# Kernel tuning notes

Hardware: AMD Instinct MI355X
Metric: run time of the kernel (lower is better)

The kernel has to match this reference:

```python
import math
import jax, jax.numpy as jnp
from jax import lax
import numpy as np

D_MODEL = 1024
BATCH = 32
SEQ = 2048
DEPTH = 2

HEAD_DIM = 64
A_HEADS = 6
IDX_HEADS = 8
IDX_DIM = 64
A_TOPK_MAX = 256
A_Q_BLOCK = 128
B_SLOTS = 4
B_PATTERNS = ((128, 1), (512, 4), (2048, 16))
B_GROUPS = 3
B_PAD = 2048
B_Q_BLOCK = 64
C_HEADS = 6
C_BLOCK = 256
C_TOPK = 3
C_Q_CHUNK = 32
N_BUCKETS = 32
MAX_DISTANCE = 2048
N_BIAS_HEADS = A_HEADS + B_GROUPS * B_SLOTS + C_HEADS
D_FF = 4 * D_MODEL
PLE_DIM = 256
N_BRANCH = 3
ALPHA = (2 * DEPTH) ** 0.25
BETA = (8 * DEPTH) ** -0.25
LN_EPS = 1e-5
NEG = -1e30

IN_WIDTHS = (
    A_HEADS * HEAD_DIM, HEAD_DIM, HEAD_DIM,
    IDX_HEADS * IDX_DIM, IDX_DIM, IDX_HEADS,
    B_GROUPS * B_SLOTS * HEAD_DIM, B_SLOTS * HEAD_DIM, B_SLOTS * HEAD_DIM,
    C_HEADS * HEAD_DIM, C_HEADS * HEAD_DIM, C_HEADS * HEAD_DIM,
)
D_IN = sum(IN_WIDTHS)
SPLIT_POINTS = tuple(int(c) for c in np.cumsum(IN_WIDTHS)[:-1])


def layer_norm(x, g, b):
    xf = x.astype(jnp.float32)
    mu = jnp.mean(xf, axis=-1, keepdims=True)
    var = jnp.mean(jnp.square(xf - mu), axis=-1, keepdims=True)
    return ((xf - mu) * lax.rsqrt(var + LN_EPS) * g + b).astype(x.dtype)


def rel_bucket(dist):
    n = jnp.maximum(dist, 0)
    max_exact = N_BUCKETS // 2
    nf = jnp.maximum(n, 1).astype(jnp.float32)
    large = max_exact + (jnp.log(nf / max_exact) / math.log(MAX_DISTANCE / max_exact)
                         * (N_BUCKETS - max_exact)).astype(jnp.int32)
    large = jnp.minimum(large, N_BUCKETS - 1)
    return jnp.where(n < max_exact, n, large)


def masked_softmax(logits, mask):
    return jax.nn.softmax(jnp.where(mask, logits.astype(jnp.float32), NEG), axis=-1)


def dsa_mixer(q, k, v, iq, ik, iw, bias_tab):
    bsz, s_len = q.shape[0], q.shape[1]
    topk = min(A_TOPK_MAX, s_len // 4)
    scale = HEAD_DIM ** -0.5
    iscale = IDX_DIM ** -0.5
    kpos = jnp.arange(s_len)
    qloc = jnp.arange(A_Q_BLOCK)

    def block(t0):
        qb = lax.dynamic_slice_in_dim(q, t0, A_Q_BLOCK, axis=1)
        iqb = lax.dynamic_slice_in_dim(iq, t0, A_Q_BLOCK, axis=1)
        iwb = lax.dynamic_slice_in_dim(iw, t0, A_Q_BLOCK, axis=1)
        tpos = t0 + qloc
        sc = jnp.einsum('bqhd,bsd->bqhs', iqb, ik) * iscale
        index = jnp.einsum('bqh,bqhs->bqs', iwb, jax.nn.relu(sc)).astype(jnp.float32)
        causal = kpos[None, :] <= tpos[:, None]
        index = jnp.where(causal[None], index, -jnp.inf)
        _, sel = lax.top_k(index, topk)
        ksel = jax.vmap(lambda kb, ib: kb[ib])(k, sel)
        vsel = jax.vmap(lambda vb, ib: vb[ib])(v, sel)
        dist = tpos[None, :, None] - sel
        bias = jnp.moveaxis(bias_tab[rel_bucket(dist)], -1, 2)
        logits = jnp.einsum('bqhd,bqkd->bqhk', qb, ksel).astype(jnp.float32) * scale + bias
        probs = masked_softmax(logits, (dist >= 0)[:, :, None, :])
        return jnp.einsum('bqhk,bqkd->bqhd', probs.astype(v.dtype), vsel)

    starts = jnp.arange(s_len // A_Q_BLOCK) * A_Q_BLOCK
    out = lax.map(block, starts)
    return jnp.moveaxis(out, 0, 1).reshape(bsz, s_len, A_HEADS * HEAD_DIM)


def dilated_mixer(q, k, v, bias_tab):
    bsz, s_len = q.shape[0], q.shape[1]
    scale = HEAD_DIM ** -0.5
    kp = jnp.pad(k, ((0, 0), (B_PAD, 0), (0, 0), (0, 0)))
    vp = jnp.pad(v, ((0, 0), (B_PAD, 0), (0, 0), (0, 0)))
    qloc = jnp.arange(B_Q_BLOCK)

    def block(t0):
        qb = lax.dynamic_slice_in_dim(q, t0, B_Q_BLOCK, axis=1)
        tpos = t0 + qloc
        maxes, denoms, outs = [], [], []
        for g, (win, dil) in enumerate(B_PATTERNS):
            offs = jnp.arange(win // dil + 1) * dil
            kc = lax.dynamic_slice_in_dim(kp, t0 + B_PAD - win, B_Q_BLOCK + win, axis=1)
            vc = lax.dynamic_slice_in_dim(vp, t0 + B_PAD - win, B_Q_BLOCK + win, axis=1)
            lidx = qloc[:, None] + win - offs[None, :]
            kg = kc[:, lidx]
            vg = vc[:, lidx]
            bias = bias_tab[rel_bucket(offs), g * B_SLOTS:(g + 1) * B_SLOTS].T
            logits = jnp.einsum('bqhd,bqjhd->bqhj', qb[:, :, g], kg).astype(jnp.float32) * scale + bias
            valid = (tpos[:, None] - offs[None, :]) >= 0
            logits = jnp.where(valid[None, :, None, :], logits, NEG)
            m = jnp.max(logits, axis=-1, keepdims=True)
            e = jnp.exp(logits - m)
            den = jnp.sum(e, axis=-1, keepdims=True)
            outs.append(jnp.einsum('bqhj,bqjhd->bqhd', (e / den).astype(v.dtype), vg))
            maxes.append(m)
            denoms.append(den)
        m_all = jnp.stack(maxes)
        wts = jnp.stack(denoms) * jnp.exp(m_all - jnp.max(m_all, axis=0, keepdims=True))
        wts = wts / jnp.sum(wts, axis=0, keepdims=True)
        return jnp.sum(wts.astype(v.dtype) * jnp.stack(outs), axis=0)

    starts = jnp.arange(s_len // B_Q_BLOCK) * B_Q_BLOCK
    out = lax.map(block, starts)
    return jnp.moveaxis(out, 0, 1).reshape(bsz, s_len, B_SLOTS * HEAD_DIM)


def moba_mixer(q, k, v, bias_tab):
    bsz, s_len, n_h, dh = q.shape
    scale = dh ** -0.5
    nblk = -(-s_len // C_BLOCK)
    pad = nblk * C_BLOCK - s_len
    kp = jnp.pad(k, ((0, 0), (0, pad), (0, 0), (0, 0)))
    vp = jnp.pad(v, ((0, 0), (0, pad), (0, 0), (0, 0)))
    kb = kp.reshape(bsz, nblk, C_BLOCK, n_h, dh)
    k_mean = jnp.mean(kb, axis=2)
    kbh = jnp.moveaxis(kb, 3, 1)
    vbh = jnp.moveaxis(vp.reshape(bsz, nblk, C_BLOCK, n_h, dh), 3, 1)
    ntop = min(C_TOPK, nblk)
    bi = jnp.arange(bsz)[:, None, None, None]
    hi = jnp.arange(n_h)[None, None, :, None]
    tab_h = bias_tab.T
    kin = jnp.arange(C_BLOCK)
    qloc = jnp.arange(C_Q_CHUNK)

    def chunk(t0):
        qc = lax.dynamic_slice_in_dim(q, t0, C_Q_CHUNK, axis=1)
        tpos = t0 + qloc
        cur = t0 // C_BLOCK
        gate = jnp.einsum('bqhd,bnhd->bqhn', qc, k_mean).astype(jnp.float32)
        gate = jnp.where(jnp.arange(nblk) < cur, gate, -jnp.inf)
        _, sel = lax.top_k(gate, ntop)
        ksel = kbh[bi, hi, sel]
        vsel = vbh[bi, hi, sel]
        dist_sel = tpos[None, :, None, None, None] - (sel[..., None] * C_BLOCK + kin)
        bias_sel = tab_h[hi[..., None], rel_bucket(dist_sel)]
        l_sel = jnp.einsum('bqhd,bqhnkd->bqhnk', qc, ksel).astype(jnp.float32) * scale + bias_sel
        valid_sel = jnp.broadcast_to((sel < cur)[..., None], l_sel.shape)
        kown = lax.dynamic_slice_in_dim(kp, cur * C_BLOCK, C_BLOCK, axis=1)
        vown = lax.dynamic_slice_in_dim(vp, cur * C_BLOCK, C_BLOCK, axis=1)
        dist_own = tpos[:, None] - (cur * C_BLOCK + kin)[None, :]
        bias_own = jnp.moveaxis(bias_tab[rel_bucket(dist_own)], -1, 1)[None]
        l_own = jnp.einsum('bqhd,bkhd->bqhk', qc, kown).astype(jnp.float32) * scale + bias_own
        valid_own = jnp.broadcast_to((dist_own >= 0)[None, :, None, :], l_own.shape)
        n_sel = ntop * C_BLOCK
        logits = jnp.concatenate([l_sel.reshape(bsz, C_Q_CHUNK, n_h, n_sel), l_own], axis=-1)
        mask = jnp.concatenate([valid_sel.reshape(bsz, C_Q_CHUNK, n_h, n_sel), valid_own], axis=-1)
        probs = masked_softmax(logits, mask).astype(v.dtype)
        p_sel = probs[..., :n_sel].reshape(bsz, C_Q_CHUNK, n_h, ntop, C_BLOCK)
        p_own = probs[..., n_sel:]
        return (jnp.einsum('bqhnk,bqhnkd->bqhd', p_sel, vsel)
                + jnp.einsum('bqhk,bkhd->bqhd', p_own, vown))

    starts = jnp.arange(s_len // C_Q_CHUNK) * C_Q_CHUNK
    out = lax.map(chunk, starts)
    return jnp.moveaxis(out, 0, 1).reshape(bsz, s_len, n_h * dh)


def setup_inputs(seed: int = 0) -> dict:
    key = jax.random.key(seed)
    ks = jax.random.split(key, 20)

    def nrm(k, shape, fan_in, gain=1.0):
        return jax.random.normal(k, shape, jnp.float32) * (gain * fan_in ** -0.5)

    def small(k, shape, s=0.02):
        return jax.random.normal(k, shape, jnp.float32) * s

    a_w = A_HEADS * HEAD_DIM
    b_w = B_SLOTS * HEAD_DIM
    c_w = C_HEADS * HEAD_DIM
    return {
        "x": jax.random.normal(ks[0], (BATCH, SEQ, D_MODEL), jnp.float32),
        "p": jax.random.normal(ks[1], (DEPTH, BATCH, SEQ, PLE_DIM), jnp.float32),
        "w_in": nrm(ks[2], (DEPTH, D_MODEL, D_IN), D_MODEL),
        "w_gate": nrm(ks[3], (DEPTH, D_MODEL, N_BRANCH * D_MODEL), D_MODEL),
        "w_br_a": nrm(ks[4], (DEPTH, a_w, D_MODEL), a_w, BETA),
        "w_br_b": nrm(ks[5], (DEPTH, b_w, D_MODEL), b_w, BETA),
        "w_br_c": nrm(ks[6], (DEPTH, c_w, D_MODEL), c_w, BETA),
        "w_out": nrm(ks[7], (DEPTH, D_MODEL, D_MODEL), D_MODEL, BETA),
        "ln1_g": 1.0 + small(ks[8], (DEPTH, D_MODEL)),
        "ln1_b": small(ks[9], (DEPTH, D_MODEL)),
        "w_up": nrm(ks[10], (DEPTH, D_MODEL, D_FF), D_MODEL, BETA),
        "w_down": nrm(ks[11], (DEPTH, D_FF, D_MODEL), D_FF, BETA),
        "w_ple_gate": nrm(ks[12], (DEPTH, D_MODEL, D_MODEL), D_MODEL),
        "w_ple": nrm(ks[13], (DEPTH, PLE_DIM, D_MODEL), PLE_DIM, BETA),
        "ln2_g": 1.0 + small(ks[14], (DEPTH, D_MODEL)),
        "ln2_b": small(ks[15], (DEPTH, D_MODEL)),
        "rel_bias": small(ks[16], (N_BUCKETS, N_BIAS_HEADS), 0.1),
    }


def reference(x, p, w_in, w_gate, w_br_a, w_br_b, w_br_c, w_out, ln1_g, ln1_b,
              w_up, w_down, w_ple_gate, w_ple, ln2_g, ln2_b, rel_bias):
    bsz, s_len, _ = x.shape
    bias_a = rel_bias[:, :A_HEADS]
    bias_b = rel_bias[:, A_HEADS:A_HEADS + B_GROUPS * B_SLOTS]
    bias_c = rel_bias[:, A_HEADS + B_GROUPS * B_SLOTS:]
    for i in range(DEPTH):
        proj = x @ w_in[i]
        aq, ak, av, iq, ik, iw, bq, bk, bv, cq, ck, cv = jnp.split(proj, SPLIT_POINTS, axis=-1)
        o_a = dsa_mixer(aq.reshape(bsz, s_len, A_HEADS, HEAD_DIM), ak, av,
                        iq.reshape(bsz, s_len, IDX_HEADS, IDX_DIM), ik, iw, bias_a)
        o_b = dilated_mixer(bq.reshape(bsz, s_len, B_GROUPS, B_SLOTS, HEAD_DIM),
                            bk.reshape(bsz, s_len, B_SLOTS, HEAD_DIM),
                            bv.reshape(bsz, s_len, B_SLOTS, HEAD_DIM), bias_b)
        o_c = moba_mixer(cq.reshape(bsz, s_len, C_HEADS, HEAD_DIM),
                         ck.reshape(bsz, s_len, C_HEADS, HEAD_DIM),
                         cv.reshape(bsz, s_len, C_HEADS, HEAD_DIM), bias_c)
        gates = jax.nn.sigmoid(x @ w_gate[i]).reshape(bsz, s_len, N_BRANCH, D_MODEL)
        merged = (gates[:, :, 0] * (o_a @ w_br_a[i])
                  + gates[:, :, 1] * (o_b @ w_br_b[i])
                  + gates[:, :, 2] * (o_c @ w_br_c[i]))
        x = layer_norm(ALPHA * x + merged @ w_out[i], ln1_g[i], ln1_b[i])
        h = jnp.square(jax.nn.relu(x @ w_up[i])) @ w_down[i]
        ple = jax.nn.sigmoid(x @ w_ple_gate[i]) * (p[i] @ w_ple[i])
        x = layer_norm(ALPHA * x + h + ple, ln2_g[i], ln2_b[i])
    return x
```

## Files before the change

### kernel.hip

```cpp
#include <hip/hip_runtime.h>
#include <hip/hip_cooperative_groups.h>
#include <cstdio>
namespace cg = cooperative_groups;

#define LAS __attribute__((address_space(3)))
#define DI __device__ __forceinline__
typedef unsigned short bf16_t;
typedef short bf16x8 __attribute__((ext_vector_type(8)));
typedef float f32x2 __attribute__((ext_vector_type(2)));
typedef float f32x4 __attribute__((ext_vector_type(4)));
typedef float f32x16 __attribute__((ext_vector_type(16)));
typedef unsigned u32x2 __attribute__((ext_vector_type(2)));
typedef unsigned u32x4 __attribute__((ext_vector_type(4)));
typedef __bf16 bf2_t __attribute__((ext_vector_type(2)));

constexpr int MTOK = 65536, SEQ = 2048, DM = 1024, NB = 32, DFF = 4096, PLE = 256;
constexpr int RM_LD = 2816;
constexpr int C_AQ = 0, C_AK = 384, C_IQ = 448, C_IK = 960, C_BQ = 1024, C_BK = 1792, C_CQ = 2048, C_CK = 2432;
constexpr int T_ROWS = 768;
constexpr int R_AV = 0, R_BV = 64, R_CV = 320, R_IW = 704;
constexpr int NWIN = 3584;
constexpr float ALPHA = 1.41421356237309515f;
constexpr float LOG2E = 1.44269504088896341f;
constexpr float SC2 = 0.125f * LOG2E;
constexpr float NEGF = -1e30f;
constexpr int LDS_BYTES = 131072;

constexpr size_t WO_IN = 0;
constexpr size_t WO_G = WO_IN + (size_t)NWIN * 1024;
constexpr size_t WO_BA = WO_G + (size_t)3072 * 1024;
constexpr size_t WO_BB = WO_BA + (size_t)1024 * 384;
constexpr size_t WO_BC = WO_BB + (size_t)1024 * 256;
constexpr size_t WO_OUT = WO_BC + (size_t)1024 * 384;
constexpr size_t WO_UP = WO_OUT + (size_t)1024 * 1024;
constexpr size_t WO_DN = WO_UP + (size_t)4096 * 1024;
constexpr size_t WO_PG = WO_DN + (size_t)1024 * 4096;
constexpr size_t WO_PL = WO_PG + (size_t)1024 * 1024;
constexpr size_t W_LAYER = WO_PL + (size_t)1024 * 256;

constexpr size_t WS_WB = 0;
constexpr size_t WS_LUT = WS_WB + 2 * W_LAYER * 2;
constexpr size_t WS_KMEAN = WS_LUT + (size_t)24 * 2048 * 4;
constexpr size_t WS_MASK = WS_KMEAN + (size_t)32 * 6 * 8 * 64 * 4;
constexpr size_t WS_XB = WS_MASK + (size_t)MTOK * 64 * 4;
constexpr size_t WS_PB = WS_XB + (size_t)MTOK * 1024 * 2;
constexpr size_t WS_OABC = WS_PB + (size_t)2 * MTOK * 256 * 2;
constexpr size_t WS_R1 = WS_OABC + (size_t)MTOK * 1024 * 2;
constexpr size_t WS_END = WS_R1 + (size_t)MTOK * 4096 * 2;

struct Args {
    const float* in[17];
    float* out;
    unsigned char* ws;
    int ph_lo, ph_hi;
};

DI unsigned short f2bf(float f) { unsigned u = __float_as_uint(f); u += 0x7FFFu + ((u >> 16) & 1u); return (unsigned short)(u >> 16); }
DI unsigned pk2(float lo, float hi) { f32x2 v = {lo, hi}; bf2_t b = __builtin_convertvector(v, bf2_t); return __builtin_bit_cast(unsigned, b); }
DI float bf_lo(unsigned w) { return __uint_as_float(w << 16); }
DI float bf_hi(unsigned w) { return __uint_as_float(w & 0xFFFF0000u); }
DI float bf2f(bf16_t b) { return __uint_as_float(((unsigned)b) << 16); }
DI float sigmoidf_(float x) { return __builtin_amdgcn_rcpf(1.0f + __expf(-x)); }
#define MFMA32(a, b, c) __builtin_amdgcn_mfma_f32_32x32x16_bf16((a), (b), (c), 0, 0, 0)

namespace pg8 {
constexpr int BM = 256, BK = 64, HALF = 128, HTB = HALF * BK * 2, NXCD = 8, WGM = 8;
DI int lds_byte(int r, int c) { const int st = (r >> 4) * 2 + (c >> 5), rr = r & 15, cc = c & 31, ob = rr * 64 + cc * 2; return st * 1024 + (ob ^ (((ob >> 9) & 1) << 5)); }
DI void stage_rc(int b, int& R, int& C) { const int st = b / 1024, sb = b % 1024, swz = sb ^ (((sb >> 9) & 1) << 5); R = (st >> 1) * 16 + swz / 64; C = (st & 1) * 32 + (swz % 64) / 2; }
DI int perm32(int rho) { const int n = rho >> 4, i = rho & 15; return 8 * (i >> 2) + 4 * n + (i & 3); }

struct Unit { int pm, pn; };
struct Gemm { const bf16_t* A; const bf16_t* Bt; int lda, ldb, K; };

struct StaticOrder {
    int nM, nN, nwg, G, c;
    DI void init(int nM_, int nN_, int G_, int c_) { nM = nM_; nN = nN_; nwg = nM * nN; G = G_; c = c_; }
    DI bool next(int i, Unit& u) const {
        const long L = (long)i * G + c; if (L >= nwg) return false;
        int wgid = (int)L; { const int q = nwg / NXCD, r = nwg % NXCD, xcd = wgid % NXCD, off = wgid / NXCD; wgid = (xcd < r ? xcd * (q + 1) : r * (q + 1) + (xcd - r) * q) + off; }
        const int nig = WGM * nN, gid = wgid / nig, fm = gid * WGM, gsz = (nM - fm) < WGM ? (nM - fm) : WGM;
        u.pm = fm + ((wgid % nig) % gsz); u.pn = (wgid % nig) / gsz; return true;
    }
};
struct Order3 {
    StaticOrder base;
    DI bool next(int i, Unit& u) const { Unit v; if (!base.next(i / 3, v)) return false; u.pm = v.pm; u.pn = (i % 3) * 4 + v.pn; return true; }
};

template <int ACT  > struct EpiBf16 {
    static constexpr bool PERM = true;
    bf16_t* O; int ldc;
    DI void operator()(const f32x4 (&acc)[2][2][4][2], const Unit& u, int wr, int wc, int fr, int fq) const {
        const int row0 = u.pm * BM + wr * 64 + fr, col0 = u.pn * BM + wc * 32 + 8 * fq;
#pragma unroll
        for (int ai = 0; ai < 2; ++ai)
#pragma unroll
            for (int m = 0; m < 4; ++m) { bf16_t* rowp = O + (size_t)(row0 + ai * HALF + m * 16) * ldc + col0;
#pragma unroll
                for (int bj = 0; bj < 2; ++bj) { f32x4 v0 = acc[ai][bj][m][0], v1 = acc[ai][bj][m][1];
                    if (ACT == 1) {
#pragma unroll
                        for (int j = 0; j < 4; ++j) { float a = fmaxf(v0[j], 0.f), b = fmaxf(v1[j], 0.f); v0[j] = a * a; v1[j] = b * b; } }
                    u32x4 w; w.x = pk2(v0[0], v0[1]); w.y = pk2(v0[2], v0[3]); w.z = pk2(v1[0], v1[1]); w.w = pk2(v1[2], v1[3]);
                    *(u32x4*)(rowp + bj * HALF) = w; } }
    }
};
struct EpiGate {
    static constexpr bool PERM = true;
    const bf16_t* obr; bf16_t* mg;
    DI void operator()(const f32x4 (&acc)[2][2][4][2], const Unit& u, int wr, int wc, int fr, int fq) const {
        const int b = u.pn >> 2, colt = (u.pn & 3) * BM;
        const int row0 = u.pm * BM + wr * 64 + fr, col0 = colt + wc * 32 + 8 * fq;
#pragma unroll
        for (int ai = 0; ai < 2; ++ai)
#pragma unroll
            for (int m = 0; m < 4; ++m) { const size_t row = (size_t)(row0 + ai * HALF + m * 16);
#pragma unroll
                for (int bj = 0; bj < 2; ++bj) { const f32x4 v0 = acc[ai][bj][m][0], v1 = acc[ai][bj][m][1];
                    const u32x4 ob = *(const u32x4*)(obr + row * 3072 + b * 1024 + col0 + bj * HALF);
                    bf16_t* mp = mg + row * 1024 + col0 + bj * HALF;
                    float r[8];
                    r[0] = sigmoidf_(v0[0]) * bf_lo(ob.x); r[1] = sigmoidf_(v0[1]) * bf_hi(ob.x); r[2] = sigmoidf_(v0[2]) * bf_lo(ob.y); r[3] = sigmoidf_(v0[3]) * bf_hi(ob.y);
                    r[4] = sigmoidf_(v1[0]) * bf_lo(ob.z); r[5] = sigmoidf_(v1[1]) * bf_hi(ob.z); r[6] = sigmoidf_(v1[2]) * bf_lo(ob.w); r[7] = sigmoidf_(v1[3]) * bf_hi(ob.w);
                    if (b > 0) { const u32x4 pm_ = *(const u32x4*)mp;
                        r[0] += bf_lo(pm_.x); r[1] += bf_hi(pm_.x); r[2] += bf_lo(pm_.y); r[3] += bf_hi(pm_.y); r[4] += bf_lo(pm_.z); r[5] += bf_hi(pm_.z); r[6] += bf_lo(pm_.w); r[7] += bf_hi(pm_.w); }
                    u32x4 w; w.x = pk2(r[0], r[1]); w.y = pk2(r[2], r[3]); w.z = pk2(r[4], r[5]); w.w = pk2(r[6], r[7]);
                    *(u32x4*)mp = w; } }
    }
};
struct EpiT1 {
    static constexpr bool PERM = true;
    bf16_t* T;
    DI void operator()(const f32x4 (&acc)[2][2][4][2], const Unit& u, int wr, int wc, int fr, int fq) const {
        const int row0 = u.pm * BM + wr * 64 + fr, col0 = u.pn * BM + wc * 32 + 8 * fq;
#pragma unroll
        for (int ai = 0; ai < 2; ++ai)
#pragma unroll
            for (int m = 0; m < 4; ++m) { const size_t row = (size_t)(row0 + ai * HALF + m * 16);
#pragma unroll
                for (int bj = 0; bj < 2; ++bj) { const f32x4 v0 = acc[ai][bj][m][0], v1 = acc[ai][bj][m][1];
                    bf16_t* tp = T + row * 1024 + col0 + bj * HALF;
                    const u32x4 ob = *(const u32x4*)tp;
                    float r[8];
                    r[0] = sigmoidf_(v0[0]) * bf_lo(ob.x); r[1] = sigmoidf_(v0[1]) * bf_hi(ob.x); r[2] = sigmoidf_(v0[2]) * bf_lo(ob.y); r[3] = sigmoidf_(v0[3]) * bf_hi(ob.y);
                    r[4] = sigmoidf_(v1[0]) * bf_lo(ob.z); r[5] = sigmoidf_(v1[1]) * bf_hi(ob.z); r[6] = sigmoidf_(v1[2]) * bf_lo(ob.w); r[7] = sigmoidf_(v1[3]) * bf_hi(ob.w);
                    u32x4 w; w.x = pk2(r[0], r[1]); w.y = pk2(r[2], r[3]); w.z = pk2(r[4], r[5]); w.w = pk2(r[6], r[7]);
                    *(u32x4*)tp = w; } }
    }
};
template <bool HAS_T> struct EpiRes {
    static constexpr bool PERM = false;
    const float* xin; float* y; const bf16_t* T;
    DI void operator()(const f32x4 (&acc)[2][2][4][2], const Unit& u, int wr, int wc, int fr, int fq) const {
        const int row0 = u.pm * BM + wr * 64 + fr, col0 = u.pn * BM + wc * 32 + 4 * fq;
#pragma unroll
        for (int ai = 0; ai < 2; ++ai)
#pragma unroll
            for (int m = 0; m < 4; ++m) { const size_t ro = (size_t)(row0 + ai * HALF + m * 16) * 1024 + col0;
#pragma unroll
                for (int bj = 0; bj < 2; ++bj)
#pragma unroll
                    for (int n = 0; n < 2; ++n) { const size_t o = ro + bj * HALF + n * 16;
                        const f32x4 xv = *(const f32x4*)(xin + o); f32x4 r = acc[ai][bj][m][n] + xv * ALPHA;
                        if (HAS_T) { const u32x2 tv = *(const u32x2*)(T + o); r[0] += bf_lo(tv.x); r[1] += bf_hi(tv.x); r[2] += bf_lo(tv.y); r[3] += bf_hi(tv.y); }
                        *(f32x4*)(y + o) = r; } }
    }
};

template <class Epi, class Sched>
DI void gemm_phase(LAS unsigned char* lds, const Gemm g, const Sched& S, const Epi& E, const int tid) {
    const int wid = __builtin_amdgcn_readfirstlane(tid >> 6), lane = tid & 63, wr = wid >> 2, wc = wid & 3, fr = lane & 15, fq = lane >> 4;
    const int K = g.K, nt = K / BK;
    unsigned voffA[2], voffB[2];
#pragma unroll
    for (int i = 0; i < 2; ++i) { int R, C; stage_rc(tid * 16 + i * 8192, R, C); const int Rb = Epi::PERM ? ((R & ~31) + perm32(R & 31)) : R;
        voffA[i] = (unsigned)(R * g.lda + C) * 2u; voffB[i] = (unsigned)(Rb * g.ldb + C) * 2u; }
    const size_t kstep = (size_t)(BK * 2);
    const size_t hstepA = (size_t)HALF * g.lda * 2, hstepB = (size_t)HALF * g.ldb * 2;
    const size_t tstepA = 2 * hstepA, tstepB = 2 * hstepB;
    const unsigned ldsw = (unsigned)wid * 1024u;
    const int aoff = lds_byte(wr * 64 + fr, fq * 8), boff = lds_byte(wc * 32 + fr, fq * 8);
#define PG8_SA(b, h) (((b) * 2 + (h)) * HTB)
#define PG8_SB(b, h) ((4 + (b) * 2 + (h)) * HTB)
#define PG8_STAGE(bufoff, gbase, voff) do { _Pragma("unroll") for (int _i = 0; _i < 2; ++_i) \
        __builtin_amdgcn_global_load_lds((const unsigned*)((const char*)(gbase) + (voff)[_i]), (LAS unsigned*)(lds + (bufoff) + ldsw + _i * 8192), 16, 0, 0); } while (0)
#define PG8_LDA(dst, b, h) do { _Pragma("unroll") for (int m = 0; m < 4; ++m) _Pragma("unroll") for (int k = 0; k < 2; ++k) dst[m][k] = *(const LAS bf16x8*)(lds + PG8_SA(b, h) + aoff + m * 2048 + k * 1024); } while (0)
#define PG8_LDB(dst, b, h) do { _Pragma("unroll") for (int n = 0; n < 2; ++n) _Pragma("unroll") for (int k = 0; k < 2; ++k) dst[n][k] = *(const LAS bf16x8*)(lds + PG8_SB(b, h) + boff + n * 2048 + k * 1024); } while (0)
#define PG8_MMA(ai, bj, At, Bt) do { __builtin_amdgcn_s_setprio(1); _Pragma("unroll") for (int m = 0; m < 4; ++m) _Pragma("unroll") for (int n = 0; n < 2; ++n) _Pragma("unroll") for (int k = 0; k < 2; ++k) \
        acc[ai][bj][m][n] = __builtin_amdgcn_mfma_f32_16x16x32_bf16(Bt[n][k], At[m][k], acc[ai][bj][m][n], 0, 0, 0); __builtin_amdgcn_s_setprio(0); } while (0)
#define PG8_WAIT_V(n) asm volatile("s_waitcnt vmcnt(" #n ")" ::: "memory")
#define PG8_WAIT_L(n) asm volatile("s_waitcnt lgkmcnt(" #n ")" ::: "memory")
#define PG8_BAR __builtin_amdgcn_s_barrier()
#define PG8_SCHED __builtin_amdgcn_sched_barrier(0)
    Unit cur, nxt; int ui = 0;
    if (!S.next(0, cur)) return;
    f32x4 acc[2][2][4][2];
#pragma unroll
    for (int a = 0; a < 2; ++a)
#pragma unroll
        for (int b = 0; b < 2; ++b)
#pragma unroll
            for (int m = 0; m < 4; ++m)
#pragma unroll
                for (int n = 0; n < 2; ++n) acc[a][b][m][n] = (f32x4){0.f, 0.f, 0.f, 0.f};
    bf16x8 At[4][2], B0[2][2], B1[2][2];
    const char* cA = (const char*)g.A + (size_t)cur.pm * tstepA; const char* cB = (const char*)g.Bt + (size_t)cur.pn * tstepB;
    PG8_STAGE(PG8_SB(0, 0), cB, voffB); PG8_STAGE(PG8_SA(0, 0), cA, voffA); PG8_STAGE(PG8_SB(0, 1), cB + hstepB, voffB); PG8_STAGE(PG8_SA(0, 1), cA + hstepA, voffA);
    if (wr == 1) PG8_BAR;
    PG8_WAIT_V(4); PG8_BAR;
    PG8_STAGE(PG8_SB(1, 0), cB + kstep, voffB); PG8_STAGE(PG8_SA(1, 0), cA + kstep, voffA); PG8_STAGE(PG8_SB(1, 1), cB + hstepB + kstep, voffB);
    PG8_WAIT_V(6); PG8_BAR;
    for (;;) {
        const bool has_next = S.next(ui + 1, nxt);
        const char* nA = has_next ? (const char*)g.A + (size_t)nxt.pm * tstepA : cA; const char* nB = has_next ? (const char*)g.Bt + (size_t)nxt.pn * tstepB : cB;
        for (int t = 0; t < nt; t += 2) {
            const bool last = (t == nt - 2);
            const char* a1 = cA + (size_t)(t + 1) * kstep;
            const char* a2 = last ? nA : cA + (size_t)(t + 2) * kstep; const char* b2 = last ? nB : cB + (size_t)(t + 2) * kstep;
            const char* a3 = a2 + kstep; const char* b3 = b2 + kstep;
            PG8_LDB(B0, 0, 0); PG8_SCHED; PG8_LDA(At, 0, 0); PG8_STAGE(PG8_SA(1, 1), a1 + hstepA, voffA);
            PG8_WAIT_L(8); PG8_BAR; PG8_WAIT_L(0); PG8_MMA(0, 0, At, B0); PG8_BAR; PG8_SCHED;
            PG8_LDB(B1, 0, 1); PG8_STAGE(PG8_SB(0, 0), b2, voffB);
            PG8_BAR; PG8_WAIT_L(0); PG8_MMA(0, 1, At, B1); PG8_BAR;
            PG8_LDA(At, 0, 1); PG8_STAGE(PG8_SA(0, 0), a2, voffA);
            PG8_BAR; PG8_WAIT_L(0); PG8_MMA(1, 0, At, B0); PG8_BAR; PG8_SCHED;
            PG8_STAGE(PG8_SB(0, 1), b2 + hstepB, voffB);
            PG8_WAIT_V(6); PG8_BAR; PG8_MMA(1, 1, At, B1); PG8_BAR;
            PG8_LDB(B0, 1, 0); PG8_SCHED; PG8_LDA(At, 1, 0); PG8_STAGE(PG8_SA(0, 1), a2 + hstepA, voffA);
            PG8_WAIT_L(8); PG8_BAR; PG8_WAIT_L(0); PG8_MMA(0, 0, At, B0); PG8_BAR; PG8_SCHED;
            PG8_LDB(B1, 1, 1); PG8_STAGE(PG8_SB(1, 0), b3, voffB);
            PG8_BAR; PG8_WAIT_L(0); PG8_MMA(0, 1, At, B1); PG8_BAR;
            PG8_LDA(At, 1, 1); PG8_STAGE(PG8_SA(1, 0), a3, voffA);
            PG8_BAR; PG8_WAIT_L(0); PG8_MMA(1, 0, At, B0); PG8_BAR; PG8_SCHED;
            PG8_STAGE(PG8_SB(1, 1), b3 + hstepB, voffB);
            PG8_WAIT_V(6); PG8_BAR; PG8_MMA(1, 1, At, B1); PG8_BAR;
        }
        E(acc, cur, wr, wc, fr, fq);
        if (!has_next) break;
#pragma unroll
        for (int a = 0; a < 2; ++a)
#pragma unroll
            for (int b = 0; b < 2; ++b)
#pragma unroll
                for (int m = 0; m < 4; ++m)
#pragma unroll
                    for (int n = 0; n < 2; ++n) acc[a][b][m][n] = (f32x4){0.f, 0.f, 0.f, 0.f};
        cur = nxt; cA = nA; cB = nB; ++ui;
    }
    PG8_WAIT_V(0);
    if (wr == 0) PG8_BAR;
    PG8_BAR;
#undef PG8_SA
#undef PG8_SB
#undef PG8_STAGE
#undef PG8_LDA
#undef PG8_LDB
#undef PG8_MMA
#undef PG8_WAIT_V
#undef PG8_WAIT_L
#undef PG8_BAR
#undef PG8_SCHED
}
}

DI int win_srccol(int n) {
    if (n < 384) return n;
    if (n < 448) return 384 + (n - 384);
    if (n < 960) return 512 + (n - 448);
    if (n < 1024) return 1024 + (n - 960);
    if (n < 1792) return 1096 + (n - 1024);
    if (n < 2048) return 1864 + (n - 1792);
    if (n < 2432) return 2376 + (n - 2048);
    if (n < 2816) return 2760 + (n - 2432);
    if (n < 2880) return 448 + (n - 2816);
    if (n < 3136) return 2120 + (n - 2880);
    if (n < 3520) return 3144 + (n - 3136);
    if (n < 3528) return 1088 + (n - 3520);
    return -1;
}
DI void convT(unsigned char* shm, const float* src, int K, int Nsrc, bf16_t* dst, int Ndst, int mode, const int tid) {
    unsigned short* tl = (unsigned short*)shm;
    const int ntk = K / 64, ntiles = (Ndst / 64) * ntk;
    for (int tile = blockIdx.x; tile < ntiles; tile += gridDim.x) {
        const int n0 = (tile / ntk) * 64, k0 = (tile % ntk) * 64;
        const int nx = tid & 63, ky = tid >> 6;
        const int sc = mode ? win_srccol(n0 + nx) : (n0 + nx);
#pragma unroll
        for (int p = 0; p < 8; ++p) { const int k = k0 + ky + 8 * p; const float v = sc >= 0 ? src[(size_t)k * Nsrc + sc] : 0.f; tl[nx * 66 + ky + 8 * p] = f2bf(v); }
        __syncthreads();
#pragma unroll
        for (int p = 0; p < 8; ++p) { const int n = ky + 8 * p; dst[(size_t)(n0 + n) * K + k0 + nx] = tl[n * 66 + nx]; }
        __syncthreads();
    }
}
DI void conv_vec(const float* src, bf16_t* dst, size_t n8, const int tid) {
    for (size_t i = (size_t)blockIdx.x * 512 + tid; i < n8; i += (size_t)gridDim.x * 512) {
        const f32x4 a = *(const f32x4*)(src + i * 8), b = *(const f32x4*)(src + i * 8 + 4);
        u32x4 w; w.x = pk2(a[0], a[1]); w.y = pk2(a[2], a[3]); w.z = pk2(b[0], b[1]); w.w = pk2(b[2], b[3]);
        *(u32x4*)(dst + i * 8) = w;
    }
}
DI int rel_bucket(int n) {
    if (n < 16) return n;
    int large = 16 + (int)(logf((float)n / 16.0f) / 4.852030263919617f * 16.0f);
    return large < 31 ? large : 31;
}
DI void phase_convert(const Args& a, unsigned char* shm, const int tid) {
    bf16_t* wb = (bf16_t*)(a.ws + WS_WB);
    for (int l = 0; l < 2; ++l) {
        bf16_t* w = wb + (size_t)l * W_LAYER;
        convT(shm, a.in[2] + (size_t)l * 1024 * 3528, 1024, 3528, w + WO_IN, NWIN, 1, tid);
        convT(shm, a.in[3] + (size_t)l * 1024 * 3072, 1024, 3072, w + WO_G, 3072, 0, tid);
        convT(shm, a.in[4] + (size_t)l * 384 * 1024, 384, 1024, w + WO_BA, 1024, 0, tid);
        convT(shm, a.in[5] + (size_t)l * 256 * 1024, 256, 1024, w + WO_BB, 1024, 0, tid);
        convT(shm, a.in[6] + (size_t)l * 384 * 1024, 384, 1024, w + WO_BC, 1024, 0, tid);
        convT(shm, a.in[7] + (size_t)l * 1024 * 1024, 1024, 1024, w + WO_OUT, 1024, 0, tid);
        convT(shm, a.in[10] + (size_t)l * 1024 * 4096, 1024, 4096, w + WO_UP, 4096, 0, tid);
// ... 266 lines not shown
#pragma unroll
    for (int i = 0; i < 16; ++i) { st.o0[i] = 0.f; st.o1[i] = 0.f; }
    const int ng = (type == 1) ? 3 : 1;
    int ocol = 0;
    for (int g = 0; g < ng; ++g) {
        int qcol, kcol, vrow, bcol;
        if (type == 0) { qcol = C_AQ + hd * 64; kcol = C_AK; vrow = R_AV; bcol = hd; ocol = hd * 64; }
        else if (type == 1) { qcol = C_BQ + (g * 4 + hd) * 64; kcol = C_BK + hd * 64; vrow = R_BV + hd * 64; bcol = 6 + g * 4 + hd; ocol = 384 + hd * 64; }
        else { qcol = C_CQ + hd * 64; kcol = C_CK + hd * 64; vrow = R_CV + hd * 64; bcol = 18 + hd; ocol = 640 + hd * 64; }
        load_lut(lut, glut, bcol, lane);
        bf16x8 qf[4];
        const bf16_t* qp = prm + (size_t)(tok0 + t0 + r) * RM_LD + qcol + 8 * h;
#pragma unroll
        for (int ks = 0; ks < 4; ++ks) qf[ks] = *(const bf16x8*)(qp + 16 * ks);
        c.kg = prm + (size_t)tok0 * RM_LD + kcol;
        c.vg = prt + (size_t)vrow * MTOK + tok0;
        if (type == 0) {
            attn_range<0>(c, qf, 0, qt, t0, d00, st, maskrow, h8, 0, 0, false);
        } else if (type == 1) {
            const int win = (g == 0) ? 128 : (g == 1 ? 512 : 2048), dmask = (g == 0) ? 0 : (g == 1 ? 3 : 15);
            int lo = t0 - win; if (lo < 0) lo = 0;
            attn_range<1>(c, qf, lo >> 5, qt, t0, d00, st, maskrow, h8, win, dmask, false);
        } else {
            const int cur = qt >> 3;
            float gate[7];
            const float* km = kmean + (size_t)((b * 6 + hd) * 8) * 64 + 8 * h;
#pragma unroll
            for (int n = 0; n < 7; ++n) {
                float s = 0.f;
                if (n < cur) {
#pragma unroll
                    for (int ks = 0; ks < 4; ++ks) {
                        const f32x4 k0 = *(const f32x4*)(km + n * 64 + 16 * ks), k1 = *(const f32x4*)(km + n * 64 + 16 * ks + 4);
                        const u32x4 qw = __builtin_bit_cast(u32x4, qf[ks]);
                        s += bf_lo(qw.x) * k0[0] + bf_hi(qw.x) * k0[1] + bf_lo(qw.y) * k0[2] + bf_hi(qw.y) * k0[3]
                           + bf_lo(qw.z) * k1[0] + bf_hi(qw.z) * k1[1] + bf_lo(qw.w) * k1[2] + bf_hi(qw.w) * k1[3];
                    }
                    s += __shfl_xor(s, 32);
                } else s = -__builtin_inff();
                gate[n] = s;
            }
            unsigned sel = 0u;
#pragma unroll
            for (int rd = 0; rd < 3; ++rd) {
                float bv = -__builtin_inff(); int bi = -1;
#pragma unroll
                for (int n = 0; n < 7; ++n) if (gate[n] > bv) { bv = gate[n]; bi = n; }
                if (bi >= 0) sel |= 1u << bi;
#pragma unroll
                for (int n = 0; n < 7; ++n) if (n == bi) gate[n] = -__builtin_inff();
            }
            for (int n = 0; n < cur; ++n) {
                const bool ls = ((sel >> n) & 1u) != 0u;
                if (__ballot(ls) == 0ull) continue;
                attn_range<2>(c, qf, n * 8, n * 8 + 7, t0, d00, st, maskrow, h8, 0, 0, ls);
            }
            attn_range<3>(c, qf, cur * 8, qt, t0, d00, st, maskrow, h8, 0, 0, false);
        }
    }
    const float lt = st.l + __shfl_xor(st.l, 32);
    const float inv = 1.0f / lt;
    bf16_t* op = oabc + (size_t)(tok0 + t0 + r) * 1024 + ocol + 4 * h;
#pragma unroll
    for (int g4 = 0; g4 < 4; ++g4) {
        u32x2 w;
        w.x = pk2(st.o0[4 * g4] * inv, st.o0[4 * g4 + 1] * inv); w.y = pk2(st.o0[4 * g4 + 2] * inv, st.o0[4 * g4 + 3] * inv);
        *(u32x2*)(op + 8 * g4) = w;
        w.x = pk2(st.o1[4 * g4] * inv, st.o1[4 * g4 + 1] * inv); w.y = pk2(st.o1[4 * g4 + 2] * inv, st.o1[4 * g4 + 3] * inv);
        *(u32x2*)(op + 32 + 8 * g4) = w;
    }
}
DI void phase_attn(const Args& a, unsigned char* shm, const int tid) {
    const int wid = __builtin_amdgcn_readfirstlane(tid >> 6);
    unsigned char* wsh = shm + wid * 16384;
    LAS unsigned char* wl = (LAS unsigned char*)shm + wid * 16384;
    for (int it = 0;; ++it) {
        int b, qt; if (!task_map(it, b, qt)) break;
        const int role = (wid + it) & 7;
        if (role < 6) { attn_job(a, wsh, wl, 0, b, qt, role, tid); attn_job(a, wsh, wl, 2, b, qt, role, tid); }
        else { attn_job(a, wsh, wl, 1, b, qt, role - 6, tid); attn_job(a, wsh, wl, 1, b, qt, role - 4, tid); }
    }
}

__global__ void __launch_bounds__(512, 2) mega_fwd(Args a_) {
    extern __shared__ __attribute__((aligned(16))) unsigned char shm[];
    cg::grid_group grid = cg::this_grid();
    LAS unsigned char* lds = (LAS unsigned char*)shm;
    const int G = gridDim.x, c = blockIdx.x;
#ifndef PROBE_REP
#define PROBE_REP -2
#endif
    const int ph_lo = a_.ph_lo, ph_hi = a_.ph_hi;
    const int wave_id = __builtin_amdgcn_readfirstlane(threadIdx.x >> 6);
    for (int phx = 2 * ph_lo; phx < 2 * ph_hi; ++phx) {
        const int ph = phx >> 1;
        if (phx & 1) { const bool rep = (PROBE_REP == -1) ? (ph == 0) : (ph > 0 && (ph - 1) % 9 == PROBE_REP); if (!rep) continue; }
        const Args& a = a_;
        int tid = wave_id * 64 + (int)__builtin_amdgcn_mbcnt_hi(~0u, __builtin_amdgcn_mbcnt_lo(~0u, 0u)); asm volatile("" : "+v"(tid));
        bf16_t* xb = (bf16_t*)(a.ws + WS_XB);
        bf16_t* r1 = (bf16_t*)(a.ws + WS_R1);
        bf16_t* oabc = (bf16_t*)(a.ws + WS_OABC);
        if (ph == 0) phase_convert(a, shm, tid);
        else {
            const int l = (ph - 1) / 9, sp = (ph - 1) % 9;
            const bf16_t* w = (const bf16_t*)(a.ws + WS_WB) + (size_t)l * W_LAYER;
            const float* xin = (l == 0) ? a.in[0] : a.out;
            if (sp == 0) {
                { pg8::Gemm g{xb, w + WO_IN, 1024, 1024, 1024}; pg8::StaticOrder S; S.init(256, 11, G, c); pg8::EpiBf16<0> E{r1, RM_LD}; pg8::gemm_phase(lds, g, S, E, tid); }
                { pg8::Gemm g{w + WO_IN + (size_t)RM_LD * 1024, xb, 1024, 1024, 1024}; pg8::StaticOrder S; S.init(3, 256, G, c); pg8::EpiBf16<0> E{r1 + (size_t)MTOK * RM_LD, MTOK}; pg8::gemm_phase(lds, g, S, E, tid); }
            } else if (sp == 1) phase_a1(a, shm, tid);
            else if (sp == 2) phase_attn(a, shm, tid);
            else if (sp == 3) {
                pg8::StaticOrder S; S.init(256, 4, G, c);
                { pg8::Gemm g{oabc, w + WO_BA, 1024, 384, 384}; pg8::EpiBf16<0> E{r1, 3072}; pg8::gemm_phase(lds, g, S, E, tid); }
                { pg8::Gemm g{oabc + 384, w + WO_BB, 1024, 256, 256}; pg8::EpiBf16<0> E{r1 + 1024, 3072}; pg8::gemm_phase(lds, g, S, E, tid); }
                { pg8::Gemm g{oabc + 640, w + WO_BC, 1024, 384, 384}; pg8::EpiBf16<0> E{r1 + 2048, 3072}; pg8::gemm_phase(lds, g, S, E, tid); }
                { pg8::Gemm g{xb, w + WO_G, 1024, 1024, 1024}; pg8::Order3 S3; S3.base = S; pg8::EpiGate E{r1, r1 + (size_t)MTOK * 3072}; pg8::gemm_phase(lds, g, S3, E, tid); }
            } else if (sp == 4) {
                pg8::Gemm g{r1 + (size_t)MTOK * 3072, w + WO_OUT, 1024, 1024, 1024}; pg8::StaticOrder S; S.init(256, 4, G, c);
                pg8::EpiRes<false> E{xin, a.out, nullptr}; pg8::gemm_phase(lds, g, S, E, tid);
            } else if (sp == 5) phase_ln(a.out, xb, a.in[8] + l * 1024, a.in[9] + l * 1024, tid);
            else if (sp == 6) {
                { pg8::Gemm g{xb, w + WO_UP, 1024, 1024, 1024}; pg8::StaticOrder S; S.init(256, 16, G, c); pg8::EpiBf16<1> E{r1, 4096}; pg8::gemm_phase(lds, g, S, E, tid); }
                pg8::StaticOrder S; S.init(256, 4, G, c);
                { pg8::Gemm g{(const bf16_t*)(a.ws + WS_PB) + (size_t)l * MTOK * 256, w + WO_PL, 256, 256, 256}; pg8::EpiBf16<0> E{oabc, 1024}; pg8::gemm_phase(lds, g, S, E, tid); }
                { pg8::Gemm g{xb, w + WO_PG, 1024, 1024, 1024}; pg8::EpiT1 E{oabc}; pg8::gemm_phase(lds, g, S, E, tid); }
            } else if (sp == 7) {
                pg8::Gemm g{r1, w + WO_DN, 4096, 4096, 4096}; pg8::StaticOrder S; S.init(256, 4, G, c);
                pg8::EpiRes<true> E{a.out, a.out, oabc}; pg8::gemm_phase(lds, g, S, E, tid);
            } else phase_ln(a.out, xb, a.in[14] + l * 1024, a.in[15] + l * 1024, tid);
        }
        if (phx + 1 < 2 * ph_hi) grid.sync();
    }
}

#ifndef N_LAUNCH_MODE
#define N_LAUNCH_MODE 1
#endif
extern "C" void kernel_launch(void* const* d_in, const int* in_sizes, int n_in, void* d_out, int out_size, void* d_ws, size_t ws_size, hipStream_t stream) {
    static int grid = 0;
    if (grid == 0) {
        if (n_in != 17 || out_size != MTOK * DM || ws_size < WS_END) { fprintf(stderr, "kernel_launch: unexpected shapes (n_in %d out %d ws %zu need %zu)\n", n_in, out_size, ws_size, (size_t)WS_END); grid = -1; return; }
        int dev = 0, cus = 0, per_cu = 0;
        hipGetDevice(&dev);
        hipDeviceGetAttribute(&cus, hipDeviceAttributeMultiprocessorCount, dev);
        if (hipFuncSetAttribute((const void*)mega_fwd, hipFuncAttributeMaxDynamicSharedMemorySize, LDS_BYTES) != hipSuccess) { fprintf(stderr, "kernel_launch: hipFuncSetAttribute failed\n"); grid = -1; return; }
        hipOccupancyMaxActiveBlocksPerMultiprocessor(&per_cu, (const void*)mega_fwd, 512, LDS_BYTES);
        if (per_cu < 1) { fprintf(stderr, "kernel_launch: occupancy query says %d\n", per_cu); per_cu = 1; }
        (void)hipGetLastError();
        grid = cus * per_cu;
    }
    if (grid < 0) return;
    Args a{};
    for (int i = 0; i < 17; ++i) a.in[i] = (const float*)d_in[i];
    a.out = (float*)d_out; a.ws = (unsigned char*)d_ws;
#if N_LAUNCH_MODE == 0
    for (int ph = 0; ph < 19; ++ph) {
        a.ph_lo = ph; a.ph_hi = ph + 1;
        hipLaunchKernelGGL(mega_fwd, dim3(grid), dim3(512), LDS_BYTES, stream, a);
    }
#else
    a.ph_lo = 0; a.ph_hi = 19;
    void* args[] = {&a};
    hipError_t e = hipLaunchCooperativeKernel((const void*)mega_fwd, dim3(grid), dim3(512), args, LDS_BYTES, stream);
    if (e != hipSuccess) fprintf(stderr, "cooperative launch failed: %s (grid %d)\n", hipGetErrorString(e), grid);
#endif
}
```

Before: 9.783 ms.

## Replace cooperative grid.sync with hierarchical per-XCD atomic barrier

Adds a two-level software grid barrier. Blocks first arrive on a counter for their own XCD, then the last arrival on each XCD arrives on a global counter and releases its local waiters through a per-XCD generation word. It replaces cg grid.sync for every phase after the first, aiming to cut cross-die atomic contention and barrier latency in the 19-phase megakernel. The GEMM staging offsets are also recomputed from one base offset plus a 64-row stride, which saves a register. The change needs an extra memset of the barrier words on each launch and a spin timeout fallback, and it risks memory-ordering bugs or hangs.

```diff
diff --git a/kernel.hip b/kernel.hip
--- a/kernel.hip
+++ b/kernel.hip
@@ -24,7 +24,7 @@
 constexpr float LOG2E = 1.44269504088896341f;
 constexpr float SC2 = 0.125f * LOG2E;
 constexpr float NEGF = -1e30f;
-constexpr int LDS_BYTES = 131072;
+constexpr int LDS_BYTES = 131072 + 16;
 
 constexpr size_t WO_IN = 0;
 constexpr size_t WO_G = WO_IN + (size_t)NWIN * 1024;
@@ -46,7 +46,8 @@
 constexpr size_t WS_PB = WS_XB + (size_t)MTOK * 1024 * 2;
 constexpr size_t WS_OABC = WS_PB + (size_t)2 * MTOK * 256 * 2;
 constexpr size_t WS_R1 = WS_OABC + (size_t)MTOK * 1024 * 2;
-constexpr size_t WS_END = WS_R1 + (size_t)MTOK * 4096 * 2;
+constexpr size_t WS_BAR = WS_R1 + (size_t)MTOK * 4096 * 2;
+constexpr size_t WS_END = WS_BAR + (size_t)3456 * 4;
 
 struct Args {
     const float* in[17];
@@ -171,10 +172,10 @@
 DI void gemm_phase(LAS unsigned char* lds, const Gemm g, const Sched& S, const Epi& E, const int tid) {
     const int wid = __builtin_amdgcn_readfirstlane(tid >> 6), lane = tid & 63, wr = wid >> 2, wc = wid & 3, fr = lane & 15, fq = lane >> 4;
     const int K = g.K, nt = K / BK;
-    unsigned voffA[2], voffB[2];
-#pragma unroll
-    for (int i = 0; i < 2; ++i) { int R, C; stage_rc(tid * 16 + i * 8192, R, C); const int Rb = Epi::PERM ? ((R & ~31) + perm32(R & 31)) : R;
-        voffA[i] = (unsigned)(R * g.lda + C) * 2u; voffB[i] = (unsigned)(Rb * g.ldb + C) * 2u; }
+    unsigned voffA_, voffB_;
+    { int R, C; stage_rc(tid * 16, R, C); const int Rb = Epi::PERM ? ((R & ~31) + perm32(R & 31)) : R;
+      voffA_ = (unsigned)(R * g.lda + C) * 2u; voffB_ = (unsigned)(Rb * g.ldb + C) * 2u; }
+    const size_t p64offA = (size_t)64 * g.lda * 2, p64offB = (size_t)64 * g.ldb * 2;
     const size_t kstep = (size_t)(BK * 2);
     const size_t hstepA = (size_t)HALF * g.lda * 2, hstepB = (size_t)HALF * g.ldb * 2;
     const size_t tstepA = 2 * hstepA, tstepB = 2 * hstepB;
@@ -183,7 +184,7 @@
 #define PG8_SA(b, h) (((b) * 2 + (h)) * HTB)
 #define PG8_SB(b, h) ((4 + (b) * 2 + (h)) * HTB)
 #define PG8_STAGE(bufoff, gbase, voff) do { _Pragma("unroll") for (int _i = 0; _i < 2; ++_i) \
-        __builtin_amdgcn_global_load_lds((const unsigned*)((const char*)(gbase) + (voff)[_i]), (LAS unsigned*)(lds + (bufoff) + ldsw + _i * 8192), 16, 0, 0); } while (0)
+        __builtin_amdgcn_global_load_lds((const unsigned*)((const char*)(gbase) + (size_t)_i * p64##voff + (v##voff##_)), (LAS unsigned*)(lds + (bufoff) + ldsw + _i * 8192), 16, 0, 0); } while (0)
 #define PG8_LDA(dst, b, h) do { _Pragma("unroll") for (int m = 0; m < 4; ++m) _Pragma("unroll") for (int k = 0; k < 2; ++k) dst[m][k] = *(const LAS bf16x8*)(lds + PG8_SA(b, h) + aoff + m * 2048 + k * 1024); } while (0)
 #define PG8_LDB(dst, b, h) do { _Pragma("unroll") for (int n = 0; n < 2; ++n) _Pragma("unroll") for (int k = 0; k < 2; ++k) dst[n][k] = *(const LAS bf16x8*)(lds + PG8_SB(b, h) + boff + n * 2048 + k * 1024); } while (0)
 #define PG8_MMA(ai, bj, At, Bt) do { __builtin_amdgcn_s_setprio(1); _Pragma("unroll") for (int m = 0; m < 4; ++m) _Pragma("unroll") for (int n = 0; n < 2; ++n) _Pragma("unroll") for (int k = 0; k < 2; ++k) \
@@ -205,10 +206,10 @@
                 for (int n = 0; n < 2; ++n) acc[a][b][m][n] = (f32x4){0.f, 0.f, 0.f, 0.f};
     bf16x8 At[4][2], B0[2][2], B1[2][2];
     const char* cA = (const char*)g.A + (size_t)cur.pm * tstepA; const char* cB = (const char*)g.Bt + (size_t)cur.pn * tstepB;
-    PG8_STAGE(PG8_SB(0, 0), cB, voffB); PG8_STAGE(PG8_SA(0, 0), cA, voffA); PG8_STAGE(PG8_SB(0, 1), cB + hstepB, voffB); PG8_STAGE(PG8_SA(0, 1), cA + hstepA, voffA);
+    PG8_STAGE(PG8_SB(0, 0), cB, offB); PG8_STAGE(PG8_SA(0, 0), cA, offA); PG8_STAGE(PG8_SB(0, 1), cB + hstepB, offB); PG8_STAGE(PG8_SA(0, 1), cA + hstepA, offA);
     if (wr == 1) PG8_BAR;
     PG8_WAIT_V(4); PG8_BAR;
-    PG8_STAGE(PG8_SB(1, 0), cB + kstep, voffB); PG8_STAGE(PG8_SA(1, 0), cA + kstep, voffA); PG8_STAGE(PG8_SB(1, 1), cB + hstepB + kstep, voffB);
+    PG8_STAGE(PG8_SB(1, 0), cB + kstep, offB); PG8_STAGE(PG8_SA(1, 0), cA + kstep, offA); PG8_STAGE(PG8_SB(1, 1), cB + hstepB + kstep, offB);
     PG8_WAIT_V(6); PG8_BAR;
     for (;;) {
         const bool has_next = S.next(ui + 1, nxt);
@@ -218,21 +219,21 @@
             const char* a1 = cA + (size_t)(t + 1) * kstep;
             const char* a2 = last ? nA : cA + (size_t)(t + 2) * kstep; const char* b2 = last ? nB : cB + (size_t)(t + 2) * kstep;
             const char* a3 = a2 + kstep; const char* b3 = b2 + kstep;
-            PG8_LDB(B0, 0, 0); PG8_SCHED; PG8_LDA(At, 0, 0); PG8_STAGE(PG8_SA(1, 1), a1 + hstepA, voffA);
+            PG8_LDB(B0, 0, 0); PG8_SCHED; PG8_LDA(At, 0, 0); PG8_STAGE(PG8_SA(1, 1), a1 + hstepA, offA);
             PG8_WAIT_L(8); PG8_BAR; PG8_WAIT_L(0); PG8_MMA(0, 0, At, B0); PG8_BAR; PG8_SCHED;
-            PG8_LDB(B1, 0, 1); PG8_STAGE(PG8_SB(0, 0), b2, voffB);
+            PG8_LDB(B1, 0, 1); PG8_STAGE(PG8_SB(0, 0), b2, offB);
             PG8_BAR; PG8_WAIT_L(0); PG8_MMA(0, 1, At, B1); PG8_BAR;
-            PG8_LDA(At, 0, 1); PG8_STAGE(PG8_SA(0, 0), a2, voffA);
+            PG8_LDA(At, 0, 1); PG8_STAGE(PG8_SA(0, 0), a2, offA);
             PG8_BAR; PG8_WAIT_L(0); PG8_MMA(1, 0, At, B0); PG8_BAR; PG8_SCHED;
-            PG8_STAGE(PG8_SB(0, 1), b2 + hstepB, voffB);
+            PG8_STAGE(PG8_SB(0, 1), b2 + hstepB, offB);
             PG8_WAIT_V(6); PG8_BAR; PG8_MMA(1, 1, At, B1); PG8_BAR;
-            PG8_LDB(B0, 1, 0); PG8_SCHED; PG8_LDA(At, 1, 0); PG8_STAGE(PG8_SA(0, 1), a2 + hstepA, voffA);
+            PG8_LDB(B0, 1, 0); PG8_SCHED; PG8_LDA(At, 1, 0); PG8_STAGE(PG8_SA(0, 1), a2 + hstepA, offA);
             PG8_WAIT_L(8); PG8_BAR; PG8_WAIT_L(0); PG8_MMA(0, 0, At, B0); PG8_BAR; PG8_SCHED;
-            PG8_LDB(B1, 1, 1); PG8_STAGE(PG8_SB(1, 0), b3, voffB);
+            PG8_LDB(B1, 1, 1); PG8_STAGE(PG8_SB(1, 0), b3, offB);
             PG8_BAR; PG8_WAIT_L(0); PG8_MMA(0, 1, At, B1); PG8_BAR;
-            PG8_LDA(At, 1, 1); PG8_STAGE(PG8_SA(1, 0), a3, voffA);
+            PG8_LDA(At, 1, 1); PG8_STAGE(PG8_SA(1, 0), a3, offA);
             PG8_BAR; PG8_WAIT_L(0); PG8_MMA(1, 0, At, B0); PG8_BAR; PG8_SCHED;
-            PG8_STAGE(PG8_SB(1, 1), b3 + hstepB, voffB);
+            PG8_STAGE(PG8_SB(1, 1), b3 + hstepB, offB);
             PG8_WAIT_V(6); PG8_BAR; PG8_MMA(1, 1, At, B1); PG8_BAR;
         }
         E(acc, cur, wr, wc, fr, fq);
@@ -665,6 +666,62 @@
     }
 }
 
+#define XB_TMO      128
+#define XB_XCNT(j)  (256  + 64 * (j))
+#define XB_XSUB(j)  (1280 + 64 * (j))
+#define XB_XGEN(j)  (2304 + 64 * (j))
+#define XB_TOP      3328
+#define XB_TOPGEN   3392
+#define XCD_BAR_WORDS 3456
+#define XB_SPIN_CAP (1u << 20)
+DI unsigned xb_ld(unsigned* p)              { return __hip_atomic_load(p, __ATOMIC_RELAXED, __HIP_MEMORY_SCOPE_AGENT); }
+DI unsigned xb_add(unsigned* p, unsigned v) { return __hip_atomic_fetch_add(p, v, __ATOMIC_RELAXED, __HIP_MEMORY_SCOPE_AGENT); }
+DI unsigned xb_xcc_id() { return (unsigned)__builtin_amdgcn_s_getreg((3 << 11) | 20) & 0xFu; }
+#define XB_SPIN(cond, bar) do { unsigned _sp = 0; while (cond) { __builtin_amdgcn_s_sleep(1); \
+    if ((++_sp & 255u) == 0u) { if (xb_ld(&(bar)[XB_TMO])) break; if (_sp > XB_SPIN_CAP) { atomicAdd(&(bar)[XB_TMO], 1u); break; } } } } while (0)
+struct XcdBarrier { unsigned* bar; unsigned x; volatile LAS unsigned* st; };
+DI void xcd_barrier_complete(unsigned* bar, unsigned x, unsigned& nloc, unsigned& nx) {
+    const unsigned G = gridDim.x * gridDim.y * gridDim.z;
+    unsigned sum, cnt, mine, sp = 0u;
+    for (;;) {
+        sum = 0u; cnt = 0u; mine = 0u;
+#pragma unroll
+        for (unsigned j = 0; j < 16; ++j) { const unsigned c = xb_ld(&bar[XB_XCNT(j)]); sum += c; cnt += (c > 0u) ? 1u : 0u; mine = (j == x) ? c : mine; }
+        if (sum == G) break;
+        __builtin_amdgcn_s_sleep(1);
+        if ((++sp & 255u) == 0u) { if (xb_ld(&bar[XB_TMO])) break; if (sp > XB_SPIN_CAP) { atomicAdd(&bar[XB_TMO], 1u); break; } }
+    }
+    nloc = mine > 0u ? mine : 1u; nx = cnt > 0u ? cnt : 1u;
+}
+DI void xcd_barrier(const XcdBarrier& b, const int tid) {
+    asm volatile("s_waitcnt vmcnt(0)" ::: "memory");
+    __syncthreads();
+    if (tid == 0) {
+        unsigned* bar = b.bar;
+        __builtin_amdgcn_s_waitcnt(0);
+        unsigned nloc = b.st[0], nx = b.st[1];
+        if (nloc == 0u) { xcd_barrier_complete(bar, b.x, nloc, nx); b.st[0] = nloc; b.st[1] = nx; }
+        const unsigned old = xb_add(&bar[XB_XSUB(b.x)], 1u);
+        const unsigned gen = old / nloc;
+        if (old + 1u == (gen + 1u) * nloc) {
+            __builtin_amdgcn_fence(__ATOMIC_RELEASE, "agent");
+            asm volatile("s_waitcnt vmcnt(0)" ::: "memory");
+            const unsigned og = xb_add(&bar[XB_TOP], 1u);
+            const unsigned tg = og / nx;
+            if (og + 1u == (tg + 1u) * nx) xb_add(&bar[XB_TOPGEN], 1u);
+            else XB_SPIN(xb_ld(&bar[XB_TOPGEN]) == tg, bar);
+            __builtin_amdgcn_fence(__ATOMIC_ACQUIRE, "agent");
+            xb_add(&bar[XB_XGEN(b.x)], 1u);
+            asm volatile("s_waitcnt vmcnt(0)" ::: "memory");
+        } else {
+            XB_SPIN(xb_ld(&bar[XB_XGEN(b.x)]) == gen, bar);
+            __builtin_amdgcn_fence(__ATOMIC_ACQUIRE, "agent");
+            asm volatile("s_waitcnt vmcnt(0)" ::: "memory");
+        }
+    }
+    __syncthreads();
+}
+
 __global__ void __launch_bounds__(512, 2) mega_fwd(Args a_) {
     extern __shared__ __attribute__((aligned(16))) unsigned char shm[];
     cg::grid_group grid = cg::this_grid();
@@ -675,6 +732,12 @@
 #endif
     const int ph_lo = a_.ph_lo, ph_hi = a_.ph_hi;
     const int wave_id = __builtin_amdgcn_readfirstlane(threadIdx.x >> 6);
+    XcdBarrier xbar;
+    { volatile LAS unsigned* st = (volatile LAS unsigned*)(lds + 131072);
+      if (threadIdx.x == 0) { st[0] = 0u; st[1] = 0u; }
+      __syncthreads();
+      xbar.bar = (unsigned*)(a_.ws + WS_BAR); xbar.x = xb_xcc_id(); xbar.st = st;
+      if (threadIdx.x == 0) (void)xb_add(&xbar.bar[XB_XCNT(xbar.x)], 1u); }
     for (int phx = 2 * ph_lo; phx < 2 * ph_hi; ++phx) {
         const int ph = phx >> 1;
         if (phx & 1) { const bool rep = (PROBE_REP == -1) ? (ph == 0) : (ph > 0 && (ph - 1) % 9 == PROBE_REP); if (!rep) continue; }
@@ -713,7 +776,7 @@
                 pg8::EpiRes<true> E{a.out, a.out, oabc}; pg8::gemm_phase(lds, g, S, E, tid);
             } else phase_ln(a.out, xb, a.in[14] + l * 1024, a.in[15] + l * 1024, tid);
         }
-        if (phx + 1 < 2 * ph_hi) grid.sync();
+        if (phx + 1 < 2 * ph_hi) { if (ph == 0) grid.sync(); else xcd_barrier(xbar, tid); }
     }
 }
 
@@ -734,6 +797,7 @@
         grid = cus * per_cu;
     }
     if (grid < 0) return;
+    if (hipMemsetAsync((char*)d_ws + WS_BAR, 0, (size_t)3456 * 4, stream) != hipSuccess) { fprintf(stderr, "kernel_launch: memset of the barrier words failed\n"); return; }
     Args a{};
     for (int i = 0; i < 17; ++i) a.in[i] = (const float*)d_in[i];
     a.out = (float*)d_out; a.ws = (unsigned char*)d_ws;
```

Result: faster. 9.574 ms (-2.1%).
